# Kernel tuning notes

Hardware: AMD Instinct MI355X
Metric: run time of the kernel (lower is better)

The kernel has to match this reference:

```python
"""Hybrid decoder layer: post-norm DeepNorm macaron block whose token-mixing sub-layer runs two parallel branches
(sliding-window GQA with attention sinks, and a Mamba-2 SSD mixer) on the same normalised input, merged Griffin-style by
per-channel sigmoid gates, then one output projection.

Inputs : x (BATCH, SEQ, D_MODEL) float32 plus per-layer parameters stacked along a leading DEPTH axis.
Output : (BATCH, SEQ, D_MODEL).
"""
import math
import jax, jax.numpy as jnp
from jax import lax

D_MODEL = 1024
BATCH = 2
SEQ = 8192
DEPTH = 1

N_Q_HEADS = 16
N_KV_HEADS = 4
HEAD_DIM = 64
WINDOW = 128
ATTN_BLOCK = 128
ATTN_Q = N_Q_HEADS * HEAD_DIM
ATTN_KV = N_KV_HEADS * HEAD_DIM
SSM_EXPAND = 2
D_INNER = SSM_EXPAND * D_MODEL
SSM_HEAD_DIM = 64
N_SSM_HEADS = D_INNER // SSM_HEAD_DIM
N_SSM_GROUPS = 4
HEADS_PER_GROUP = N_SSM_HEADS // N_SSM_GROUPS
D_STATE = 128
CONV_WIDTH = 4
CHUNK = 128
CONV_DIM = D_INNER + 2 * N_SSM_GROUPS * D_STATE
OFF_Q = 0
OFF_K = OFF_Q + ATTN_Q
OFF_V = OFF_K + ATTN_KV
OFF_Z = OFF_V + ATTN_KV
OFF_XBC = OFF_Z + D_INNER
OFF_DT = OFF_XBC + CONV_DIM
OFF_GA = OFF_DT + N_SSM_HEADS
OFF_GS = OFF_GA + D_MODEL
D_IN_PROJ = OFF_GS + D_MODEL
D_FF = 2816
FFN_RES_WEIGHT = 0.5
LN_EPS = 1e-5
RMS_EPS = 1e-5
DEEPNORM_ALPHA = (2.0 * DEPTH) ** 0.25
DEEPNORM_BETA = (8.0 * DEPTH) ** -0.25


def layer_norm(x, g, b):
    xf = x.astype(jnp.float32)
    mu = jnp.mean(xf, axis=-1, keepdims=True)
    var = jnp.mean(jnp.square(xf - mu), axis=-1, keepdims=True)
    y = (xf - mu) * lax.rsqrt(var + LN_EPS)
    return (y * g.astype(jnp.float32) + b.astype(jnp.float32)).astype(x.dtype)


def swiglu(x, w_gate, w_up, w_down):
    return (jax.nn.silu(x @ w_gate) * (x @ w_up)) @ w_down


def causal_depthwise_conv(u, w, b):
    y = lax.conv_general_dilated(u, w[:, None, :], window_strides=(1,), padding=[(CONV_WIDTH - 1, 0)],
                                 dimension_numbers=("NWC", "WIO", "NWC"), feature_group_count=u.shape[-1])
    return y + b


def sliding_window_sink_attention(q, k, v, sinks):
    b, s = q.shape[0], q.shape[1]
    nb = s // ATTN_BLOCK
    rep = N_Q_HEADS // N_KV_HEADS
    qb = q.reshape(b, nb, ATTN_BLOCK, N_KV_HEADS, rep, HEAD_DIM)
    kb = k.reshape(b, nb, ATTN_BLOCK, N_KV_HEADS, HEAD_DIM)
    vb = v.reshape(b, nb, ATTN_BLOCK, N_KV_HEADS, HEAD_DIM)

    def with_prev(t):
        prev = jnp.pad(t, ((0, 0), (1, 0), (0, 0), (0, 0), (0, 0)))[:, :-1]
        return jnp.concatenate([prev, t], axis=2)

    kk, vv = with_prev(kb), with_prev(vb)
    scores = jnp.einsum("bnqgrd,bnkgd->bngrqk", qb, kk).astype(jnp.float32) * (HEAD_DIM ** -0.5)
    qi = jnp.arange(ATTN_BLOCK)[:, None] + ATTN_BLOCK
    kj = jnp.arange(2 * ATTN_BLOCK)[None, :]
    diff = qi - kj
    band = (diff >= 0) & (diff < WINDOW)
    in_cur = jnp.arange(2 * ATTN_BLOCK) >= ATTN_BLOCK
    mask = band[None] & ((jnp.arange(nb)[:, None, None] > 0) | in_cur[None, None, :])
    scores = jnp.where(mask[None, :, None, None], scores, -jnp.inf)
    sink = sinks.astype(jnp.float32).reshape(N_KV_HEADS, rep)[None, None, :, :, None, None]
    sink = jnp.broadcast_to(sink, scores.shape[:-1] + (1,))
    probs = jax.nn.softmax(jnp.concatenate([scores, sink], axis=-1), axis=-1)[..., :-1]
    out = jnp.einsum("bngrqk,bnkgd->bnqgrd", probs.astype(v.dtype), vv)
    return out.reshape(b, s, ATTN_Q)


def segsum_exp(a):
    t = a.shape[-1]
    rep = jnp.broadcast_to(a[..., None], a.shape + (t,))
    strict = jnp.tril(jnp.ones((t, t), dtype=bool), -1)
    cs = jnp.cumsum(jnp.where(strict, rep, 0.0), axis=-2)
    incl = jnp.tril(jnp.ones((t, t), dtype=bool), 0)
    return jnp.exp(jnp.where(incl, cs, -jnp.inf))


def ssd_chunked(x, dt, A, B, C):
    b, L = x.shape[0], x.shape[1]
    nc = L // CHUNK
    G, K, P, N = N_SSM_GROUPS, HEADS_PER_GROUP, SSM_HEAD_DIM, D_STATE
    xdt = (x * dt[..., None]).reshape(b, nc, CHUNK, G, K, P)
    dA = (dt * A).reshape(b, nc, CHUNK, G, K).transpose(0, 1, 3, 4, 2)
    Bc = B.reshape(b, nc, CHUNK, G, N)
    Cc = C.reshape(b, nc, CHUNK, G, N)
    A_cum = jnp.cumsum(dA, axis=-1)
    Lmat = segsum_exp(dA)
    CB = jnp.einsum("bclgn,bcsgn->bcgls", Cc, Bc)
    y_diag = jnp.einsum("bcgls,bcgkls,bcsgkp->bclgkp", CB, Lmat, xdt)
    decay_states = jnp.exp(A_cum[..., -1:] - A_cum)
    states = jnp.einsum("bclgn,bcgkl,bclgkp->bcgkpn", Bc, decay_states, xdt)
    chunk_decay = jnp.exp(A_cum[..., -1])

    def step(h, inp):
        s_c, d_c = inp
        return d_c[..., None, None] * h + s_c, h

    h0 = jnp.zeros((b, G, K, P, N), dtype=x.dtype)
    _, prev = lax.scan(step, h0, (jnp.moveaxis(states, 1, 0), jnp.moveaxis(chunk_decay, 1, 0)))
    prev = jnp.moveaxis(prev, 0, 1)
    y_off = jnp.einsum("bclgn,bcgkpn,bcgkl->bclgkp", Cc, prev, jnp.exp(A_cum))
    return (y_diag + y_off).reshape(b, L, G, K, P)


def ssd_branch(z, xbc, dt_raw, conv_w, conv_b, dt_bias, a_log, d_skip, norm_w):
    b, L = z.shape[0], z.shape[1]
    xbc = jax.nn.silu(causal_depthwise_conv(xbc, conv_w, conv_b))
    xs = xbc[..., :D_INNER]
    Bs = xbc[..., D_INNER:D_INNER + N_SSM_GROUPS * D_STATE].reshape(b, L, N_SSM_GROUPS, D_STATE)
    Cs = xbc[..., D_INNER + N_SSM_GROUPS * D_STATE:].reshape(b, L, N_SSM_GROUPS, D_STATE)
    xh = xs.astype(jnp.float32).reshape(b, L, N_SSM_GROUPS, HEADS_PER_GROUP, SSM_HEAD_DIM)
    dt = jax.nn.softplus(dt_raw.astype(jnp.float32) + dt_bias.astype(jnp.float32))
    dt = dt.reshape(b, L, N_SSM_GROUPS, HEADS_PER_GROUP)
    A = -jnp.exp(a_log.astype(jnp.float32)).reshape(N_SSM_GROUPS, HEADS_PER_GROUP)
    y = ssd_chunked(xh, dt, A, Bs.astype(jnp.float32), Cs.astype(jnp.float32))
    y = y + d_skip.astype(jnp.float32).reshape(N_SSM_GROUPS, HEADS_PER_GROUP)[..., None] * xh
    u = (y.reshape(b, L, D_INNER) * jax.nn.silu(z.astype(jnp.float32))).reshape(b, L, N_SSM_GROUPS, -1)
    u = u * lax.rsqrt(jnp.mean(jnp.square(u), axis=-1, keepdims=True) + RMS_EPS)
    u = u.reshape(b, L, D_INNER) * norm_w.astype(jnp.float32)
    return u.astype(z.dtype)


def hybrid_mixer(h, w_in, conv_w, conv_b, dt_bias, a_log, d_skip, ssm_norm_w, sinks, w_attn_branch, w_ssm_branch, w_out):
    b, s = h.shape[0], h.shape[1]
    proj = h @ w_in
    q = proj[..., OFF_Q:OFF_K].reshape(b, s, N_Q_HEADS, HEAD_DIM)
    k = proj[..., OFF_K:OFF_V].reshape(b, s, N_KV_HEADS, HEAD_DIM)
    v = proj[..., OFF_V:OFF_Z].reshape(b, s, N_KV_HEADS, HEAD_DIM)
    z = proj[..., OFF_Z:OFF_XBC]
    xbc = proj[..., OFF_XBC:OFF_DT]
    dt_raw = proj[..., OFF_DT:OFF_GA]
    gate_attn = jax.nn.sigmoid(proj[..., OFF_GA:OFF_GS])
    gate_ssm = jax.nn.sigmoid(proj[..., OFF_GS:])
    y_attn = sliding_window_sink_attention(q, k, v, sinks) @ w_attn_branch
    y_ssm = ssd_branch(z, xbc, dt_raw, conv_w, conv_b, dt_bias, a_log, d_skip, ssm_norm_w) @ w_ssm_branch
    merged = gate_attn * y_attn + gate_ssm * y_ssm
    return merged @ w_out


def _normal(k, shape, scale):
    return jax.random.normal(k, shape, jnp.float32) * scale


def setup_inputs(seed: int = 0) -> dict:
    key = jax.random.key(seed)
    ks = jax.random.split(key, 32)
    ffn_in = D_MODEL ** -0.5
    ffn_out = (D_FF ** -0.5) * DEEPNORM_BETA
    u = jax.random.uniform(ks[10], (DEPTH, N_SSM_HEADS), jnp.float32)
    dt0 = jnp.exp(u * (math.log(0.1) - math.log(0.001)) + math.log(0.001))
    dt_bias = dt0 + jnp.log(-jnp.expm1(-dt0))
    return {
        "x": jax.random.normal(ks[0], (BATCH, SEQ, D_MODEL), jnp.float32),
        "ffn1_w_gate": _normal(ks[1], (DEPTH, D_MODEL, D_FF), ffn_in),
        "ffn1_w_up": _normal(ks[2], (DEPTH, D_MODEL, D_FF), ffn_in),
        "ffn1_w_down": _normal(ks[3], (DEPTH, D_FF, D_MODEL), ffn_out),
        "ln1_g": 1.0 + _normal(ks[4], (DEPTH, D_MODEL), 0.02),
        "ln1_b": _normal(ks[5], (DEPTH, D_MODEL), 0.02),
        "w_in": _normal(ks[6], (DEPTH, D_MODEL, D_IN_PROJ), D_MODEL ** -0.5),
        "conv_w": _normal(ks[7], (DEPTH, CONV_WIDTH, CONV_DIM), CONV_WIDTH ** -0.5),
        "conv_b": _normal(ks[8], (DEPTH, CONV_DIM), 0.02),
        "dt_bias": dt_bias,
        "a_log": jnp.log(jax.random.uniform(ks[11], (DEPTH, N_SSM_HEADS), jnp.float32, 1.0, 16.0)),
        "d_skip": 1.0 + _normal(ks[12], (DEPTH, N_SSM_HEADS), 0.02),
        "ssm_norm_w": 1.0 + _normal(ks[13], (DEPTH, D_INNER), 0.02),
        "sinks": _normal(ks[14], (DEPTH, N_Q_HEADS), 0.5),
        "w_attn_branch": _normal(ks[15], (DEPTH, ATTN_Q, D_MODEL), ATTN_Q ** -0.5),
        "w_ssm_branch": _normal(ks[16], (DEPTH, D_INNER, D_MODEL), D_INNER ** -0.5),
        "w_out": _normal(ks[17], (DEPTH, D_MODEL, D_MODEL), (D_MODEL ** -0.5) * DEEPNORM_BETA),
        "ln2_g": 1.0 + _normal(ks[18], (DEPTH, D_MODEL), 0.02),
        "ln2_b": _normal(ks[19], (DEPTH, D_MODEL), 0.02),
        "ffn2_w_gate": _normal(ks[20], (DEPTH, D_MODEL, D_FF), ffn_in),
        "ffn2_w_up": _normal(ks[21], (DEPTH, D_MODEL, D_FF), ffn_in),
        "ffn2_w_down": _normal(ks[22], (DEPTH, D_FF, D_MODEL), ffn_out),
        "ln3_g": 1.0 + _normal(ks[23], (DEPTH, D_MODEL), 0.02),
        "ln3_b": _normal(ks[24], (DEPTH, D_MODEL), 0.02),
    }


def reference(x, ffn1_w_gate, ffn1_w_up, ffn1_w_down, ln1_g, ln1_b, w_in, conv_w, conv_b, dt_bias, a_log, d_skip,
              ssm_norm_w, sinks, w_attn_branch, w_ssm_branch, w_out, ln2_g, ln2_b, ffn2_w_gate, ffn2_w_up,
              ffn2_w_down, ln3_g, ln3_b):
    for i in range(DEPTH):
        x = layer_norm(DEEPNORM_ALPHA * x + FFN_RES_WEIGHT * swiglu(x, ffn1_w_gate[i], ffn1_w_up[i], ffn1_w_down[i]),
                       ln1_g[i], ln1_b[i])
        mix = hybrid_mixer(x, w_in[i], conv_w[i], conv_b[i], dt_bias[i], a_log[i], d_skip[i], ssm_norm_w[i],
                           sinks[i], w_attn_branch[i], w_ssm_branch[i], w_out[i])
        x = layer_norm(DEEPNORM_ALPHA * x + mix, ln2_g[i], ln2_b[i])
        x = layer_norm(DEEPNORM_ALPHA * x + FFN_RES_WEIGHT * swiglu(x, ffn2_w_gate[i], ffn2_w_up[i], ffn2_w_down[i]),
                       ln3_g[i], ln3_b[i])
    return x
```

## Files before the change

kernel.hip:

```cpp
#include <hip/hip_runtime.h>
#include <hip/hip_cooperative_groups.h>
#include <cstdio>
#include <cstdint>
namespace cg = cooperative_groups;
namespace pg8 {
#define PG8_LAS __attribute__((address_space(3)))
typedef unsigned short bf16_t;
typedef short bf16x8 __attribute__((ext_vector_type(8)));
typedef float f32x4 __attribute__((ext_vector_type(4)));
typedef unsigned u32x4 __attribute__((ext_vector_type(4)));
constexpr int BM = 256, BK = 64, HALF = 128, HTB = HALF * BK * 2  , STAGE_BYTES = 8 * HTB, NXCD = 8, WGM = 8;

__host__ __device__ __forceinline__ int lds_byte(int r, int c) { const int st = (r >> 4) * 2 + (c >> 5), rr = r & 15, cc = c & 31, ob = rr * 64 + cc * 2; return st * 1024 + (ob ^ (((ob >> 9) & 1) << 5)); }
__host__ __device__ __forceinline__ void stage_rc(int b, int& R, int& C) { const int st = b / 1024, sb = b % 1024, swz = sb ^ (((sb >> 9) & 1) << 5); R = (st >> 1) * 16 + swz / 64; C = (st & 1) * 32 + (swz % 64) / 2; }
__host__ __device__ __forceinline__ int perm32(int rho) { const int n = rho >> 4, i = rho & 15; return 8 * (i >> 2) + 4 * n + (i & 3); }

struct Unit { int pm, pn; };
struct Gemm { const bf16_t* A; const bf16_t* Bt; int M, N, K, lda; };

struct StaticOrder {
    int nM, nN, nwg, G, c;
    __host__ __device__ void init(int M, int N, int G_, int c_) { nM = M / BM; nN = N / BM; nwg = nM * nN; G = G_; c = c_; }
    __host__ __device__ bool next(int i, Unit& u) const {
        const long L = (long)i * G + c; if (L >= nwg) return false;
// ... 218 lines not shown
typedef unsigned short bf16;
typedef float f32x4 __attribute__((ext_vector_type(4)));
typedef short bf16x8 __attribute__((ext_vector_type(8)));
typedef short bf16x4 __attribute__((ext_vector_type(4)));
typedef unsigned u32x4 __attribute__((ext_vector_type(4)));
typedef unsigned u32x2 __attribute__((ext_vector_type(2)));
using pg8::cvtpk; using pg8::bflo; using pg8::bfhi; using pg8::siluf_; using pg8::sigmoidf_;
constexpr int NWAVES = 8, NTHR = 512;
constexpr int M = 16384, MB = 8192, DMODEL = 1024, DFF = 2816;
constexpr int LDP = 8704;
constexpr int PC_Q = 0, PC_Z = 1024, PC_K = 3072, PC_V = 3328, PC_XBC = 3584, PC_GA = 6656, PC_GS = 7680;
constexpr int NPROJ = 8960;
constexpr float LN_EPS = 1e-5f, RMS_EPS = 1e-5f;
constexpr float ALPHA = 1.189207115002721f;
constexpr size_t MiB = 1u << 20;
constexpr size_t WS_CTL = 0, WS_DEC = 512 * 1024, WS_DT = 1 * MiB, WS_WGU = 2 * MiB, WS_WD = 13 * MiB, WS_WIN = 19 * MiB, WS_WCAT = 37 * MiB, WS_WOUT = 43 * MiB, WS_X1F = 45 * MiB, WS_BIG = 109 * MiB, WS_END = 245 * MiB;
constexpr size_t DO_XB = 0, DO_ST = 32 * MiB;
constexpr int LDS_BYTES = 147456;

#define LDS_WAIT() asm volatile("s_waitcnt lgkmcnt(0)" ::: "memory")
#define MFMA16(a, b, c) __builtin_amdgcn_mfma_f32_16x16x32_bf16((a), (b), (c), 0, 0, 0)

__device__ __forceinline__ float wave_sum(float v) {
#pragma unroll
    for (int o = 1; o < 64; o <<= 1) v += __shfl_xor(v, o);
    return v;
}
__device__ __forceinline__ void tr_item(const float* W, int ldw, int k0, int n0, bf16* WT, int ldt, int drow, int dcol, LAS float* scr, int lane) {
#pragma unroll 8
    for (int i = 0; i < 32; ++i) { const int kk = 2 * i + (lane >> 5); scr[kk * 33 + (lane & 31)] = W[(size_t)(k0 + kk) * ldw + n0 + (lane & 31)]; }
    LDS_WAIT(); asm volatile("" ::: "memory");
    const int c = lane & 7;
#pragma unroll
    for (int j = 0; j < 4; ++j) { const int n = (lane >> 3) + 8 * j; const LAS float* s = scr + (8 * c) * 33 + n;
        u32x4 o; o.x = cvtpk(s[0 * 33], s[1 * 33]); o.y = cvtpk(s[2 * 33], s[3 * 33]); o.z = cvtpk(s[4 * 33], s[5 * 33]); o.w = cvtpk(s[6 * 33], s[7 * 33]);
        *(u32x4*)(WT + (size_t)(drow + n) * ldt + dcol + 8 * c) = o; }
    LDS_WAIT(); asm volatile("" ::: "memory");
}
__device__ __forceinline__ int map_in(int n0) {
    if (n0 < 1024) return n0;
    if (n0 < 1280) return PC_K + (n0 - 1024);
    if (n0 < 1536) return PC_V + (n0 - 1280);
    if (n0 < 3584) return PC_Z + (n0 - 1536);
    if (n0 < 6656) return n0;
    if (n0 < 6688) return 8704 + (n0 - 6656);
    if (n0 < 7712) return PC_GA + (n0 - 6688);
    return PC_GS + (n0 - 7712);
}
__device__ __forceinline__ void ffn_weight_items(const float* wg, const float* wu, const float* wd, bf16* Wgu, bf16* Wd, LAS float* scr, int gw, int NGW, int lane) {
    constexpr int I_G = 16 * 88, I_D = 44 * 32;
    for (int it = gw; it < 2 * I_G + I_D; it += NGW) {
        int r = it;
        if (r < 2 * I_G) { const bool up = r >= I_G; if (up) r -= I_G; const int kb = r / 88, nb = r % 88, n0 = nb * 32;
            tr_item(up ? wu : wg, DFF, kb * 64, n0, Wgu, 1024, (n0 >> 7) * 256 + (n0 & 127) + (up ? 128 : 0), kb * 64, scr, lane); continue; }
        r -= 2 * I_G; { const int kb = r / 32, nb = r % 32; tr_item(wd, 1024, kb * 64, nb * 32, Wd, DFF, nb * 32, kb * 64, scr, lane); }
    }
}
__device__ __forceinline__ void ln_rows(const float* src, float* dstf, bf16* dstb, const float* g, const float* b, int nrows, int gw, int NGW, int lane) {
    f32x4 gv[4], bv[4];
#pragma unroll
    for (int j = 0; j < 4; ++j) { gv[j] = *((const f32x4*)g + lane + 64 * j); bv[j] = *((const f32x4*)b + lane + 64 * j); }
    for (int m = gw; m < nrows; m += NGW) {
        const f32x4* xr = (const f32x4*)(src + (size_t)m * 1024) + lane;
        f32x4 v[4]; float s = 0.f;
#pragma unroll
        for (int j = 0; j < 4; ++j) { v[j] = xr[64 * j]; s += (v[j].x + v[j].y) + (v[j].z + v[j].w); }
        const float mean = wave_sum(s) * (1.f / 1024.f); float s2 = 0.f;
#pragma unroll
        for (int j = 0; j < 4; ++j) { v[j] = v[j] - mean; s2 += (v[j].x * v[j].x + v[j].y * v[j].y) + (v[j].z * v[j].z + v[j].w * v[j].w); }
        const float rstd = 1.f / sqrtf(wave_sum(s2) * (1.f / 1024.f) + LN_EPS);
#pragma unroll
        for (int j = 0; j < 4; ++j) { const f32x4 y = v[j] * rstd * gv[j] + bv[j];
            if (dstf) *((f32x4*)(dstf + (size_t)m * 1024) + lane + 64 * j) = y;
            if (dstb) { u32x2 w; w.x = cvtpk(y.x, y.y); w.y = cvtpk(y.z, y.w); *((u32x2*)(dstb + (size_t)m * 1024) + lane + 64 * j) = w; } }
    }
}
struct ConvW { f32x4 w[4][2]; f32x4 b[2]; };
__device__ __forceinline__ void conv_load_w(ConvW& cw, const float* conv_w, const float* conv_b, int xch) {
#pragma unroll
    for (int j = 0; j < 4; ++j) { cw.w[j][0] = *(const f32x4*)(conv_w + j * 3072 + xch); cw.w[j][1] = *(const f32x4*)(conv_w + j * 3072 + xch + 4); }
    cw.b[0] = *(const f32x4*)(conv_b + xch); cw.b[1] = *(const f32x4*)(conv_b + xch + 4);
}
__device__ __forceinline__ void conv8(const bf16* P, int row, int xch, const ConvW& cw, float (&o)[8]) {
    f32x4 a0 = cw.b[0], a1 = cw.b[1];
#pragma unroll
    for (int j = 0; j < 4; ++j) { const int r = row - 3 + j;
        if (r >= 0) { const u32x4 v = *(const u32x4*)(P + (size_t)r * LDP + PC_XBC + xch);
            a0[0] += cw.w[j][0][0] * bflo(v.x); a0[1] += cw.w[j][0][1] * bfhi(v.x); a0[2] += cw.w[j][0][2] * bflo(v.y); a0[3] += cw.w[j][0][3] * bfhi(v.y);
            a1[0] += cw.w[j][1][0] * bflo(v.z); a1[1] += cw.w[j][1][1] * bfhi(v.z); a1[2] += cw.w[j][1][2] * bflo(v.w); a1[3] += cw.w[j][1][3] * bfhi(v.w); } }
#pragma unroll
    for (int i = 0; i < 4; ++i) { o[i] = siluf_(a0[i]); o[4 + i] = siluf_(a1[i]); }
}
template <bool TR> __device__ __forceinline__ void conv_tile8(LAS unsigned char* dst, const bf16* P, int row0, int xch, int cgl, int lr,
                                                           const float* conv_w, const float* conv_b, const LAS float* sw) {
    ConvW cw; conv_load_w(cw, conv_w, conv_b, xch);
    u32x4 raw[11];
#pragma unroll
    for (int k = 0; k < 11; ++k) { const int r = row0 + lr * 8 - 3 + k; raw[k] = (r >= 0) ? *(const u32x4*)(P + (size_t)r * LDP + PC_XBC + xch) : (u32x4){0u, 0u, 0u, 0u}; }
    unsigned pk[8][2];
#pragma unroll
    for (int lp = 0; lp < 4; ++lp) { float o[2][8];
#pragma unroll
        for (int q = 0; q < 2; ++q) { f32x4 a0 = cw.b[0], a1 = cw.b[1];
#pragma unroll
            for (int j = 0; j < 4; ++j) { const u32x4 v = raw[2 * lp + q + j];
                a0[0] += cw.w[j][0][0] * bflo(v.x); a0[1] += cw.w[j][0][1] * bfhi(v.x); a0[2] += cw.w[j][0][2] * bflo(v.y); a0[3] += cw.w[j][0][3] * bfhi(v.y);
                a1[0] += cw.w[j][1][0] * bflo(v.z); a1[1] += cw.w[j][1][1] * bfhi(v.z); a1[2] += cw.w[j][1][2] * bflo(v.w); a1[3] += cw.w[j][1][3] * bfhi(v.w); }
            const float sc = sw ? sw[lr * 8 + 2 * lp + q] : 1.0f;
#pragma unroll
            for (int i = 0; i < 4; ++i) { o[q][i] = siluf_(a0[i]) * sc; o[q][4 + i] = siluf_(a1[i]) * sc; } }
        if (TR) {
#pragma unroll
            for (int e = 0; e < 8; ++e) pk[e][lp & 1] = cvtpk(o[0][e], o[1][e]);
            if (lp & 1) {
#pragma unroll
                for (int e = 0; e < 8; ++e) *(LAS u32x2*)(dst + (cgl * 8 + e) * 272 + lr * 16 + (lp >> 1) * 8) = (u32x2){pk[e][0], pk[e][1]}; }
        } else {
#pragma unroll
            for (int q = 0; q < 2; ++q) { u32x4 pw; pw.x = cvtpk(o[q][0], o[q][1]); pw.y = cvtpk(o[q][2], o[q][3]); pw.z = cvtpk(o[q][4], o[q][5]); pw.w = cvtpk(o[q][6], o[q][7]);
                *(LAS u32x4*)(dst + (lr * 8 + 2 * lp + q) * 272 + cgl * 16) = pw; } } }
}
__device__ __forceinline__ void chunk_decay(const float* dtbuf, int row0, int head, float bias, float Aneg, int lane, float& dt0, float& dt1, float& ac0, float& ac1) {
    float r0 = dtbuf[(size_t)(row0 + 2 * lane) * 32 + head] + bias, r1 = dtbuf[(size_t)(row0 + 2 * lane + 1) * 32 + head] + bias;
    dt0 = fmaxf(r0, 0.f) + log1pf(__expf(-fabsf(r0))); dt1 = fmaxf(r1, 0.f) + log1pf(__expf(-fabsf(r1)));
    const float a0 = dt0 * Aneg, a1 = dt1 * Aneg;
    float s = a0 + a1;
#pragma unroll
    for (int o = 1; o < 64; o <<= 1) { const float t = __shfl_up(s, o); if (lane >= o) s += t; }
    ac1 = s; ac0 = s - a1;
}

#define XB_TMO      128
#define XB_XCNT(j)  (256  + 64 * (j))
#define XB_XSUB(j)  (1280 + 64 * (j))
#define XB_XGEN(j)  (2304 + 64 * (j))
#define XB_TOP      3328
#define XB_TOPGEN   3392
#define XCD_BAR_WORDS 3456
#define XB_SPIN_CAP (1u << 18)

__device__ __forceinline__ unsigned xb_ld(unsigned* p)              { return __hip_atomic_load(p, __ATOMIC_RELAXED, __HIP_MEMORY_SCOPE_AGENT); }
__device__ __forceinline__ unsigned xb_add(unsigned* p, unsigned v) { return __hip_atomic_fetch_add(p, v, __ATOMIC_RELAXED, __HIP_MEMORY_SCOPE_AGENT); }
__device__ __forceinline__ unsigned xb_xcc_id() { return (unsigned)__builtin_amdgcn_s_getreg((3 << 11) | 20) & 0xFu; }
#define XB_SPIN(cond, bar) do { unsigned _sp = 0; while (cond) { __builtin_amdgcn_s_sleep(1); \
    if ((++_sp & 255u) == 0u) { if (xb_ld(&(bar)[XB_TMO])) break; if (_sp > XB_SPIN_CAP) { atomicAdd(&(bar)[XB_TMO], 1u); break; } } } } while (0)

struct XcdBarrier {
    unsigned* bar; unsigned x;
    volatile LAS unsigned* st;
};

__device__ __forceinline__ XcdBarrier xcd_barrier_post(unsigned* bar, volatile LAS unsigned* st) {
    XcdBarrier b; b.bar = bar; b.x = xb_xcc_id(); b.st = st;
    if (threadIdx.x == 0) (void)xb_add(&bar[XB_XCNT(b.x)], 1u);
    return b;
}
__device__ __forceinline__ void xcd_barrier_complete(unsigned* bar, unsigned x, unsigned& nloc, unsigned& nx) {
    const unsigned G = gridDim.x * gridDim.y * gridDim.z;
    unsigned sum, cnt, mine, sp = 0u;
    for (;;) {
        sum = 0u; cnt = 0u; mine = 0u;
#pragma unroll
        for (unsigned j = 0; j < 16; ++j) { const unsigned c = xb_ld(&bar[XB_XCNT(j)]); sum += c; cnt += (c > 0u) ? 1u : 0u; mine = (j == x) ? c : mine; }
        if (sum == G) break;
        __builtin_amdgcn_s_sleep(1);
        if ((++sp & 255u) == 0u) { if (xb_ld(&bar[XB_TMO])) break; if (sp > XB_SPIN_CAP) { atomicAdd(&bar[XB_TMO], 1u); break; } }
    }
    nloc = mine > 0u ? mine : 1u; nx = cnt > 0u ? cnt : 1u;
}

__device__ __forceinline__ void xcd_barrier(const XcdBarrier& b) {
    asm volatile("s_waitcnt vmcnt(0)" ::: "memory");
    __syncthreads();
    if (threadIdx.x == 0) {
        unsigned* bar = b.bar;
        __builtin_amdgcn_s_waitcnt(0);
        unsigned nloc = b.st[0], nx = b.st[1];
        if (nloc == 0u) { xcd_barrier_complete(bar, b.x, nloc, nx); b.st[0] = nloc; b.st[1] = nx; }
        const unsigned old = xb_add(&bar[XB_XSUB(b.x)], 1u);
        const unsigned gen = old / nloc;
        if (old + 1u == (gen + 1u) * nloc) {
            __builtin_amdgcn_fence(__ATOMIC_RELEASE, "agent");
            asm volatile("s_waitcnt vmcnt(0)" ::: "memory");
            const unsigned og = xb_add(&bar[XB_TOP], 1u);
            const unsigned tg = og / nx;
            if (og + 1u == (tg + 1u) * nx) xb_add(&bar[XB_TOPGEN], 1u);
            else XB_SPIN(xb_ld(&bar[XB_TOPGEN]) == tg, bar);
            __builtin_amdgcn_fence(__ATOMIC_ACQUIRE, "agent");
            xb_add(&bar[XB_XGEN(b.x)], 1u);
            asm volatile("s_waitcnt vmcnt(0)" ::: "memory");
        } else {
            XB_SPIN(xb_ld(&bar[XB_XGEN(b.x)]) == gen, bar);
            __builtin_amdgcn_fence(__ATOMIC_ACQUIRE, "agent");
            asm volatile("s_waitcnt vmcnt(0)" ::: "memory");
        }
    }
    __syncthreads();
}

constexpr int AT_QS = 0, AT_KS = 18432, AT_VT = 55296, AT_PS = 91136, AT_END = AT_PS + 8 * 16 * 336;
static_assert(AT_END <= 147456, "attention LDS");
__device__ __forceinline__ void attn_unit(LAS unsigned char* lds, bf16* P, int blk, int h, float sink, int tid_in) {
    int tid = tid_in; asm volatile("" : "+v"(tid));
    const int lane = tid & 63, w = __builtin_amdgcn_readfirstlane(tid >> 6), fr = lane & 15, kg = lane >> 4;
    const int row0 = blk * 128, g = h >> 2;
#pragma unroll
    for (int i = 0; i < 2; ++i) { const int idx = tid + 512 * i, r = idx >> 3, ch = idx & 7;
        const u32x4 v = *(const u32x4*)(P + (size_t)(row0 + r) * LDP + PC_Q + h * 64 + ch * 8); *(LAS u32x4*)(lds + AT_QS + r * 144 + ch * 16) = v; }
#pragma unroll
    for (int i = 0; i < 4; ++i) { const int idx = tid + 512 * i, kj = idx >> 3, ch = idx & 7; const int srow = (blk > 0) ? row0 - 128 + kj : row0 + (kj & 127);
        const u32x4 v = *(const u32x4*)(P + (size_t)srow * LDP + PC_K + g * 64 + ch * 8); *(LAS u32x4*)(lds + AT_KS + kj * 144 + ch * 16) = v; }
#pragma unroll
    for (int i = 0; i < 4; ++i) { const int idx = tid + 512 * i, kj = idx & 255, ch = idx >> 8; const int srow = (blk > 0) ? row0 - 128 + kj : row0 + (kj & 127);
        const u32x4 v = *(const u32x4*)(P + (size_t)srow * LDP + PC_V + g * 64 + ch * 8);
        LAS unsigned short* d = (LAS unsigned short*)(lds + AT_VT + (ch * 8) * 560 + kj * 2);
        d[0 * 280] = (unsigned short)(v.x & 0xffffu); d[1 * 280] = (unsigned short)(v.x >> 16); d[2 * 280] = (unsigned short)(v.y & 0xffffu); d[3 * 280] = (unsigned short)(v.y >> 16);
        d[4 * 280] = (unsigned short)(v.z & 0xffffu); d[5 * 280] = (unsigned short)(v.z >> 16); d[6 * 280] = (unsigned short)(v.w & 0xffffu); d[7 * 280] = (unsigned short)(v.w >> 16); }
    for (int idx = tid; idx < 64 * 12; idx += 512) { const int d = idx / 12, wv = idx % 12; *(LAS unsigned*)(lds + AT_VT + d * 560 + 512 + wv * 4) = 0u; }
    { const int row = lane >> 2, part = lane & 3; *(LAS u32x2*)(lds + AT_PS + w * 5376 + row * 336 + 288 + part * 8) = (u32x2){0u, 0u}; }
    __syncthreads();
    bf16x8 qf[2];
#pragma unroll
    for (int ks = 0; ks < 2; ++ks) qf[ks] = *(const LAS bf16x8*)(lds + AT_QS + (16 * w + fr) * 144 + (32 * ks + 8 * kg) * 2);
    f32x4 s[9];
#pragma unroll
    for (int ti = 0; ti < 9; ++ti) { const int t = w + ti; f32x4 acc = {0.f, 0.f, 0.f, 0.f};
#pragma unroll
        for (int ks = 0; ks < 2; ++ks) { const bf16x8 kf = *(const LAS bf16x8*)(lds + AT_KS + (16 * t + fr) * 144 + (32 * ks + 8 * kg) * 2); acc = MFMA16(kf, qf[ks], acc); }
        s[ti] = acc; }
    const int qi = 128 + 16 * w + fr; float mx = sink;
#pragma unroll
    for (int ti = 0; ti < 9; ++ti)
#pragma unroll
        for (int j = 0; j < 4; ++j) { const int kj = 16 * (w + ti) + 4 * kg + j, d = qi - kj; const bool valid = (d >= 0) && (d < 128) && (blk > 0 || kj >= 128);
            const float v = valid ? s[ti][j] * 0.125f : -INFINITY; s[ti][j] = v; mx = fmaxf(mx, v); }
    mx = fmaxf(mx, __shfl_xor(mx, 16)); mx = fmaxf(mx, __shfl_xor(mx, 32));
    float sum = 0.f;
#pragma unroll
    for (int ti = 0; ti < 9; ++ti) {
#pragma unroll
        for (int j = 0; j < 4; ++j) { const float p = __expf(s[ti][j] - mx); s[ti][j] = p; sum += p; }
        u32x2 pw; pw.x = cvtpk(s[ti][0], s[ti][1]); pw.y = cvtpk(s[ti][2], s[ti][3]);
        *(LAS u32x2*)(lds + AT_PS + w * 5376 + fr * 336 + (16 * ti + 4 * kg) * 2) = pw; }
    sum += __shfl_xor(sum, 16); sum += __shfl_xor(sum, 32);
    const float inv = 1.0f / (sum + __expf(sink - mx));
    LDS_WAIT(); asm volatile("" ::: "memory");
    f32x4 o[4];
#pragma unroll
    for (int dt = 0; dt < 4; ++dt) o[dt] = (f32x4){0.f, 0.f, 0.f, 0.f};
#pragma unroll
    for (int ks = 0; ks < 5; ++ks) { const bf16x8 pf = *(const LAS bf16x8*)(lds + AT_PS + w * 5376 + fr * 336 + (32 * ks + 8 * kg) * 2);
#pragma unroll
        for (int dt = 0; dt < 4; ++dt) { const bf16x8 vf = *(const LAS bf16x8*)(lds + AT_VT + (16 * dt + fr) * 560 + (16 * w + 32 * ks + 8 * kg) * 2); o[dt] = MFMA16(vf, pf, o[dt]); } }
    bf16* orow = P + (size_t)(row0 + 16 * w + fr) * LDP + PC_Q + h * 64 + 4 * kg;
#pragma unroll
    for (int dt = 0; dt < 4; ++dt) { u32x2 ow; ow.x = cvtpk(o[dt][0] * inv, o[dt][1] * inv); ow.y = cvtpk(o[dt][2] * inv, o[dt][3] * inv); *(u32x2*)(orow + 16 * dt) = ow; }
    __syncthreads();
}

constexpr int S1_BT = 0, S1_XW = 34816, S1_SW = 104448;
__device__ __forceinline__ void s1_unit(LAS unsigned char* lds, const bf16* P, const float* dtbuf, float* dec, bf16* states, int c, int g,
                                        const float* conv_w, const float* conv_b, const float* dt_bias, const float* a_log, int tid_in) {
    int tid = tid_in; asm volatile("" : "+v"(tid));
    const int lane = tid & 63, w = __builtin_amdgcn_readfirstlane(tid >> 6), fr = lane & 15, kg = lane >> 4;
    const int row0 = c * 128;
    { const int hh = 8 * g + w; const float Aneg = -__expf(a_log[hh]); float dt0, dt1, ac0, ac1;
      chunk_decay(dtbuf, row0, hh, dt_bias[hh], Aneg, lane, dt0, dt1, ac0, ac1);
      const float tot = __shfl(ac1, 63);
      LAS float* sw = (LAS float*)(lds + S1_SW) + w * 128;
      sw[2 * lane] = __expf(tot - ac0) * dt0; sw[2 * lane + 1] = __expf(tot - ac1) * dt1;
      if (lane == 63) dec[c * 32 + hh] = __expf(tot); }
    __syncthreads();
    if (tid < 256) { const int lr = tid & 15, cg = tid >> 4; conv_tile8<true>(lds + S1_BT, P, row0, 2048 + g * 128 + cg * 8, cg, lr, conv_w, conv_b, nullptr); }
#pragma unroll 1
    for (int half = 0; half < 2; ++half) {
        if (half) __syncthreads();
        { const int lr = tid & 15, cg = tid >> 4; conv_tile8<true>(lds + S1_XW, P, row0, g * 512 + half * 256 + cg * 8, cg, lr, conv_w, conv_b, (const LAS float*)(lds + S1_SW) + (half * 4 + (cg >> 3)) * 128); }
        __syncthreads();
        const int hl = w >> 1, ph = w & 1;
        f32x4 acc[2][8];
#pragma unroll
        for (int pt = 0; pt < 2; ++pt)
#pragma unroll
            for (int nt = 0; nt < 8; ++nt) acc[pt][nt] = (f32x4){0.f, 0.f, 0.f, 0.f};
#pragma unroll
        for (int ks = 0; ks < 4; ++ks) { bf16x8 xf[2];
#pragma unroll
            for (int pt = 0; pt < 2; ++pt) xf[pt] = *(const LAS bf16x8*)(lds + S1_XW + (hl * 64 + ph * 32 + 16 * pt + fr) * 272 + (32 * ks + 8 * kg) * 2);
#pragma unroll
            for (int nt = 0; nt < 8; ++nt) { const bf16x8 bfr = *(const LAS bf16x8*)(lds + S1_BT + (16 * nt + fr) * 272 + (32 * ks + 8 * kg) * 2);
#pragma unroll
                for (int pt = 0; pt < 2; ++pt) acc[pt][nt] = MFMA16(bfr, xf[pt], acc[pt][nt]); } }
        const int hh = 8 * g + half * 4 + hl;
#pragma unroll
        for (int pt = 0; pt < 2; ++pt) { bf16* sp = states + ((size_t)(c * 32 + hh) * 64 + ph * 32 + 16 * pt + fr) * 128 + 4 * kg;
#pragma unroll
            for (int nt = 0; nt < 8; ++nt) { u32x2 ow; ow.x = cvtpk(acc[pt][nt][0], acc[pt][nt][1]); ow.y = cvtpk(acc[pt][nt][2], acc[pt][nt][3]); *(u32x2*)(sp + 16 * nt) = ow; } }
    }
    __syncthreads();
}
__device__ __forceinline__ void scan_phase(bf16* states, const float* dec, int gtid, int nthr) {
    for (int e = gtid; e < 131072; e += nthr) { const int head = e >> 12; unsigned* p = (unsigned*)states + (size_t)head * 4096 + (e & 4095);
        float h0 = 0.f, h1 = 0.f;
#pragma unroll 8
        for (int c = 0; c < 64; ++c) { const float d = dec[c * 32 + head]; const unsigned v = p[(size_t)c * 131072]; p[(size_t)c * 131072] = cvtpk(h0, h1); h0 = d * h0 + bflo(v); h1 = d * h1 + bfhi(v); } }
}
constexpr int S3_CS = 0, S3_R = 34816, S3_AC = 104448, S3_DT = 108544;
__device__ __forceinline__ void s3_unit(LAS unsigned char* lds, bf16* P, const float* dtbuf, const bf16* states, int c, int g,
                                        const float* conv_w, const float* conv_b, const float* dt_bias, const float* a_log, const float* d_skip, const float* norm_w, int tid_in) {
    int tid = tid_in; asm volatile("" : "+v"(tid));
    const int lane = tid & 63, w = __builtin_amdgcn_readfirstlane(tid >> 6), fr = lane & 15, kg = lane >> 4;
    const int row0 = c * 128;
    { const int hh = 8 * g + w; const float Aneg = -__expf(a_log[hh]); float dt0, dt1, ac0, ac1;
      chunk_decay(dtbuf, row0, hh, dt_bias[hh], Aneg, lane, dt0, dt1, ac0, ac1);
      LAS float* ac = (LAS float*)(lds + S3_AC) + w * 128; LAS float* dv = (LAS float*)(lds + S3_DT) + w * 128;
      ac[2 * lane] = ac0; ac[2 * lane + 1] = ac1; dv[2 * lane] = dt0; dv[2 * lane + 1] = dt1; }
    { const int which = tid >> 8, t2 = tid & 255, cg = t2 & 15, lr = t2 >> 4;
      conv_tile8<false>(lds + (which ? S3_R : S3_CS), P, row0, (which ? 2048 : 2560) + g * 128 + cg * 8, cg, lr, conv_w, conv_b, nullptr); }
    __syncthreads();
    f32x4 cb[8];
    { bf16x8 cf[4];
#pragma unroll
    for (int ks = 0; ks < 4; ++ks) cf[ks] = *(const LAS bf16x8*)(lds + S3_CS + (16 * w + fr) * 272 + (32 * ks + 8 * kg) * 2);
#pragma unroll
    for (int ts = 0; ts < 8; ++ts) { f32x4 acc = {0.f, 0.f, 0.f, 0.f};
        if (ts <= w) {
#pragma unroll
            for (int ks = 0; ks < 4; ++ks) { const bf16x8 bfr = *(const LAS bf16x8*)(lds + S3_R + (16 * ts + fr) * 272 + (32 * ks + 8 * kg) * 2); acc = MFMA16(bfr, cf[ks], acc); } }
        cb[ts] = acc; } }
    asm volatile("" ::: "memory");
    float ssq[4] = {0.f, 0.f, 0.f, 0.f};
    const int lme = 16 * w + fr;
#pragma unroll 1
    for (int hidx = 0; hidx < 8; ++hidx) {
        if ((hidx & 3) == 0) {
            __syncthreads();
            { const int half = hidx >> 2, lr = tid & 15, cg = tid >> 4; conv_tile8<true>(lds + S3_R, P, row0, g * 512 + half * 256 + cg * 8, cg, lr, conv_w, conv_b, nullptr); }
            __syncthreads();
        }
        const int hl = hidx & 3, hh = 8 * g + hidx;
        const LAS float* ac = (const LAS float*)(lds + S3_AC) + hidx * 128; const LAS float* dv = (const LAS float*)(lds + S3_DT) + hidx * 128;
        const float acl = ac[lme];
        f32x4 accD[4], accO[4];
#pragma unroll
        for (int pt = 0; pt < 4; ++pt) { accD[pt] = (f32x4){0.f, 0.f, 0.f, 0.f}; accO[pt] = (f32x4){0.f, 0.f, 0.f, 0.f}; }
#pragma unroll
        for (int ks = 0; ks < 4; ++ks) {
            if (2 * ks <= w) { float mv[8];
#pragma unroll
                for (int tsub = 0; tsub < 2; ++tsub) { const int ts = 2 * ks + tsub; const f32x4 as = *(const LAS f32x4*)(ac + 16 * ts + 4 * kg), ds = *(const LAS f32x4*)(dv + 16 * ts + 4 * kg);
#pragma unroll
                    for (int j = 0; j < 4; ++j) { const int sidx = 16 * ts + 4 * kg + j; mv[4 * tsub + j] = (sidx <= lme) ? cb[ts][j] * __expf(acl - as[j]) * ds[j] : 0.f; } }
                u32x4 mw; mw.x = cvtpk(mv[0], mv[1]); mw.y = cvtpk(mv[2], mv[3]); mw.z = cvtpk(mv[4], mv[5]); mw.w = cvtpk(mv[6], mv[7]);
                const bf16x8 mf = __builtin_bit_cast(bf16x8, mw);
#pragma unroll
                for (int pt = 0; pt < 4; ++pt) { const int chan = hl * 64 + 16 * pt + fr;
                    const u32x2 lo = *(const LAS u32x2*)(lds + S3_R + chan * 272 + (32 * ks + 4 * kg) * 2), hi = *(const LAS u32x2*)(lds + S3_R + chan * 272 + (32 * ks + 16 + 4 * kg) * 2);
                    const u32x4 xw = {lo.x, lo.y, hi.x, hi.y}; accD[pt] = MFMA16(mf, __builtin_bit_cast(bf16x8, xw), accD[pt]); } } }
        { bf16x8 cf2[4];
#pragma unroll
          for (int ks = 0; ks < 4; ++ks) cf2[ks] = *(const LAS bf16x8*)(lds + S3_CS + (16 * w + fr) * 272 + (32 * ks + 8 * kg) * 2);
#pragma unroll
        for (int pt = 0; pt < 4; ++pt) { const bf16* pp = states + ((size_t)(c * 32 + hh) * 64 + 16 * pt + fr) * 128 + 8 * kg;
#pragma unroll
            for (int ks = 0; ks < 4; ++ks) { const bf16x8 pf = *(const bf16x8*)(pp + 32 * ks); accO[pt] = MFMA16(cf2[ks], pf, accO[pt]); }
            asm volatile("" ::: "memory"); } }
        const f32x4 al = *(const LAS f32x4*)(ac + 16 * w + 4 * kg); f32x4 ea;
#pragma unroll
        for (int j = 0; j < 4; ++j) ea[j] = __expf(al[j]);
        const float Dh = d_skip[hh];
#pragma unroll
        for (int pt = 0; pt < 4; ++pt) { const u32x2 xv = *(const LAS u32x2*)(lds + S3_R + (hl * 64 + 16 * pt + fr) * 272 + (16 * w + 4 * kg) * 2);
            const float xs[4] = {bflo(xv.x), bfhi(xv.x), bflo(xv.y), bfhi(xv.y)};
            bf16* zp = P + (size_t)(row0 + 16 * w + 4 * kg) * LDP + PC_Z + hh * 64 + 16 * pt + fr;
#pragma unroll
            for (int j = 0; j < 4; ++j) { const float y = accD[pt][j] + ea[j] * accO[pt][j] + Dh * xs[j]; const float z = __uint_as_float((unsigned)zp[(size_t)j * LDP] << 16);
                const unsigned ub = cvtpk(y * siluf_(z), 0.f) & 0xffffu; const float ur = __uint_as_float(ub << 16); ssq[j] += ur * ur; zp[(size_t)j * LDP] = (bf16)ub; } }
    }
    float rs[4];
#pragma unroll
    for (int j = 0; j < 4; ++j) { float v = ssq[j]; v += __shfl_xor(v, 1); v += __shfl_xor(v, 2); v += __shfl_xor(v, 4); v += __shfl_xor(v, 8); rs[j] = 1.0f / sqrtf(v * (1.0f / 512.0f) + RMS_EPS); }
#pragma unroll 1
    for (int hidx = 0; hidx < 8; ++hidx)
#pragma unroll
        for (int pt = 0; pt < 4; ++pt) { const int col = (8 * g + hidx) * 64 + 16 * pt + fr; const float nw = norm_w[col];
            bf16* up = P + (size_t)(row0 + 16 * w + 4 * kg) * LDP + PC_Z + col;
#pragma unroll
            for (int j = 0; j < 4; ++j) { const float u = __uint_as_float((unsigned)up[(size_t)j * LDP] << 16); up[(size_t)j * LDP] = (bf16)(cvtpk(u * rs[j] * nw, 0.f) & 0xffffu); } }
    __syncthreads();
}
typedef __attribute__((address_space(4))) const char* kptr_t;
typedef void* vp_t; typedef __attribute__((address_space(4))) const vp_t* kpp_t;
#define KARG_PTR(off) ({ kptr_t kp_ = (kptr_t)__builtin_amdgcn_kernarg_segment_ptr(); asm volatile("" : "+s"(kp_)); *(kpp_t)(kp_ + (off)); })
#define IN(i) ((const float*)KARG_PTR(8 * (i)))
#define OUTP ((float*)KARG_PTR(192))
#define WSP ((unsigned char*)KARG_PTR(200))
#define Wgu ((bf16*)(WSP + WS_WGU))
#define Wd ((bf16*)(WSP + WS_WD))
#define Win ((bf16*)(WSP + WS_WIN))
#define Wcat ((bf16*)(WSP + WS_WCAT))
#define Wout ((bf16*)(WSP + WS_WOUT))
#define x1f ((float*)(WSP + WS_X1F))
#define big ((bf16*)(WSP + WS_BIG))
#define dtbuf ((float*)(WSP + WS_DT))
#define dec ((float*)(WSP + WS_DEC))
#define xb ((bf16*)((unsigned char*)OUTP + DO_XB))
#define states ((bf16*)((unsigned char*)OUTP + DO_ST))
struct Args { const float* in[24]; float* out; unsigned char* ws; };
__global__ void __launch_bounds__(NTHR, 2) mega_fwd(Args a) {
    extern __shared__ __attribute__((aligned(16))) unsigned char lds_raw[];
    LAS unsigned char* lds = (LAS unsigned char*)lds_raw;
    cg::grid_group grid = cg::this_grid();
    const int G = gridDim.x, bid = blockIdx.x, NGW = G * NWAVES, nthr = G * NTHR;
#define TID_FRESH() ({ int t_ = threadIdx.x; asm volatile("" : "+v"(t_)); t_; })
#define PHASE_IDS const int tid = TID_FRESH(); const int lane = tid & 63, wave = __builtin_amdgcn_readfirstlane(tid >> 6), gw = bid * NWAVES + wave, gtid = bid * NTHR + tid; (void)lane; (void)gw; (void)gtid; LAS float* scr = (LAS float*)(lds + wave * 16384); (void)scr;
    volatile LAS unsigned* MISC = (volatile LAS unsigned*)(lds + LDS_BYTES - 64);
    if (threadIdx.x < 16) MISC[threadIdx.x] = 0u;
    __syncthreads();
    (void)xcd_barrier_post((unsigned*)(WSP + WS_CTL), MISC + 8);
#define GRID_BAR() do { XcdBarrier b_; b_.bar = (unsigned*)(WSP + WS_CTL); b_.x = xb_xcc_id(); b_.st = (volatile LAS unsigned*)(lds + LDS_BYTES - 64) + 8; xcd_barrier(b_); } while (0)

    { PHASE_IDS
    ffn_weight_items(IN(1), IN(2), IN(3), Wgu, Wd, scr, gw, NGW, lane);
    for (int it = gw; it < 16 * 273; it += NGW) { const int kb = it / 273, nb = it % 273, n0 = nb * 32; tr_item(IN(6), 8736, kb * 64, n0, Win, 1024, map_in(n0), kb * 64, scr, lane); }
    for (int it = gw; it < 512 + 1024 + 512; it += NGW) { int r = it;
        if (r < 512) { tr_item(IN(14), 1024, (r >> 5) * 64, (r & 31) * 32, Wcat, 1024, (r & 31) * 32, (r >> 5) * 64, scr, lane); continue; } r -= 512;
        if (r < 1024) { tr_item(IN(15), 1024, (r >> 5) * 64, (r & 31) * 32, Wcat + (size_t)1024 * 1024, 2048, (r & 31) * 32, (r >> 5) * 64, scr, lane); continue; } r -= 1024;
        tr_item(IN(16), 1024, (r >> 5) * 64, (r & 31) * 32, Wout, 1024, (r & 31) * 32, (r >> 5) * 64, scr, lane); }
    for (int i = gtid; i < 224 * 1024 / 8; i += nthr) *((u32x4*)(Win + (size_t)8736 * 1024) + i) = (u32x4){0u, 0u, 0u, 0u};
    { const float* xin = IN(0); bf16* xbo = xb;
    for (int i = gtid; i < M * 1024 / 8; i += nthr) { const f32x4 v0 = *((const f32x4*)xin + 2 * (size_t)i), v1 = *((const f32x4*)xin + 2 * (size_t)i + 1);
        u32x4 o; o.x = cvtpk(v0.x, v0.y); o.y = cvtpk(v0.z, v0.w); o.z = cvtpk(v1.x, v1.y); o.w = cvtpk(v1.z, v1.w); *((u32x4*)xbo + i) = o; } } }
    grid.sync();
#ifndef SKIP_GEMM1
    { pg8::Gemm g{xb, Wgu, M, 2 * DFF, 1024, 1024}; pg8::StaticOrder S; S.init(M, 2 * DFF, G, bid); pg8::EpiSwiGLU E{0, big, DFF};
      pg8::gemm_phase<pg8::EpiSwiGLU, pg8::StaticOrder, true, true>(lds, g, S, E); }
#endif
    GRID_BAR();
#ifndef SKIP_GEMM2
    { pg8::Gemm g{big, Wd, M, 1024, DFF, DFF}; pg8::StaticOrder S; S.init(M, 1024, G, bid); pg8::EpiResid E{0, IN(0), x1f, 1024, ALPHA, 0.5f};
      pg8::gemm_phase<pg8::EpiResid, pg8::StaticOrder, true, true>(lds, g, S, E); }
#endif
    GRID_BAR();
    { PHASE_IDS ln_rows(x1f, x1f, xb, IN(4), IN(5), M, gw, NGW, lane); }
    GRID_BAR();
#pragma unroll 1
    for (int b = 0; b < 2; ++b) {
#ifndef SKIP_GEMM3
        { pg8::Gemm g{xb + (size_t)b * MB * 1024, Win, MB, NPROJ, 1024, 1024}; pg8::StaticOrder S; S.init(MB, NPROJ, G, bid); pg8::EpiInProj E{0, big, LDP, dtbuf};
          pg8::gemm_phase<pg8::EpiInProj, pg8::StaticOrder, true, true>(lds, g, S, E); }
#endif
        GRID_BAR();
#ifndef SKIP_S1
        for (int u = bid; u < 256; u += G) s1_unit(lds, big, dtbuf, dec, states, u >> 2, u & 3, IN(7), IN(8), IN(9), IN(10), threadIdx.x);
#endif
#ifndef SKIP_ATTN
        for (int u = bid; u < 1024; u += G) attn_unit(lds, big, u >> 4, u & 15, IN(13)[u & 15], threadIdx.x);
#endif
        GRID_BAR();
        { PHASE_IDS scan_phase(states, dec, gtid, nthr); }
        GRID_BAR();
#ifndef SKIP_S3
        for (int u = bid; u < 256; u += G) s3_unit(lds, big, dtbuf, states, u >> 2, u & 3, IN(7), IN(8), IN(9), IN(10), IN(11), IN(12), threadIdx.x);
#endif
        GRID_BAR();
#ifndef SKIP_G4
        { pg8::Gemm g{big + PC_Q, Wcat, MB, 1024, 1024, LDP}; pg8::StaticOrder S; S.init(MB, 1024, G, bid); pg8::EpiGate<0> E{0, big + PC_GA, LDP, PC_GS - PC_GA, nullptr, 0};
          pg8::gemm_phase<pg8::EpiGate<0>, pg8::StaticOrder, true, true>(lds, g, S, E); }
        { pg8::Gemm g{big + PC_Z, Wcat + (size_t)1024 * 1024, MB, 1024, 2048, LDP}; pg8::StaticOrder S; S.init(MB, 1024, G, bid); pg8::EpiGate<1> E{0, big + PC_GA, LDP, PC_GS - PC_GA, xb + (size_t)b * MB * 1024, 1024};
          pg8::gemm_phase<pg8::EpiGate<1>, pg8::StaticOrder, true, true>(lds, g, S, E); }
#endif
        GRID_BAR();
    }
    { pg8::Gemm g{xb, Wout, M, 1024, 1024, 1024}; pg8::StaticOrder S; S.init(M, 1024, G, bid); pg8::EpiResid E{0, x1f, x1f, 1024, ALPHA, 1.0f};
      pg8::gemm_phase<pg8::EpiResid, pg8::StaticOrder, true, true>(lds, g, S, E); }
    GRID_BAR();
    { PHASE_IDS ffn_weight_items(IN(19), IN(20), IN(21), Wgu, Wd, scr, gw, NGW, lane);
      ln_rows(x1f, x1f, xb, IN(17), IN(18), M, gw, NGW, lane); }
    GRID_BAR();
#ifndef SKIP_GEMM5
    { pg8::Gemm g{xb, Wgu, M, 2 * DFF, 1024, 1024}; pg8::StaticOrder S; S.init(M, 2 * DFF, G, bid); pg8::EpiSwiGLU E{0, big, DFF};
      pg8::gemm_phase<pg8::EpiSwiGLU, pg8::StaticOrder, true, true>(lds, g, S, E); }
#endif
    GRID_BAR();
#ifndef SKIP_GEMM6
    { pg8::Gemm g{big, Wd, M, 1024, DFF, DFF}; pg8::StaticOrder S; S.init(M, 1024, G, bid); pg8::EpiResid E{0, x1f, OUTP, 1024, ALPHA, 0.5f};
      pg8::gemm_phase<pg8::EpiResid, pg8::StaticOrder, true, true>(lds, g, S, E); }
#endif
    GRID_BAR();
    { PHASE_IDS ln_rows(OUTP, OUTP, nullptr, IN(22), IN(23), M, gw, NGW, lane); }
}

#undef Wgu
#undef Wd
#undef Win
#undef Wcat
#undef Wout
#undef x1f
#undef big
#undef dtbuf
#undef dec
#undef xb
#undef states
extern "C" void kernel_launch(void* const* d_in, const int* in_sizes, int n_in, void* d_out, int out_size, void* d_ws, size_t ws_size, hipStream_t stream) {
    static int grid = 0;
    if (grid == 0) {
        if (n_in != 24 || out_size != M * 1024 || ws_size < WS_END) { fprintf(stderr, "kernel_launch: unexpected shapes (n_in %d out %d ws %zu)\n", n_in, out_size, ws_size); grid = -1; return; }
        int dev = 0, cus = 0, per_cu = 0;
        (void)hipGetDevice(&dev); (void)hipDeviceGetAttribute(&cus, hipDeviceAttributeMultiprocessorCount, dev);
        (void)hipFuncSetAttribute((const void*)mega_fwd, hipFuncAttributeMaxDynamicSharedMemorySize, LDS_BYTES);
        (void)hipOccupancyMaxActiveBlocksPerMultiprocessor(&per_cu, (const void*)mega_fwd, NTHR, LDS_BYTES);
        if (per_cu < 1) per_cu = 1;
        grid = cus * per_cu; if (grid > 256) grid = 256;
        (void)hipGetLastError();
    }
    if (grid < 0) return;
    if (hipMemsetAsync((char*)d_ws + WS_CTL, 0, 65536, stream) != hipSuccess) { fprintf(stderr, "memset failed\n"); return; }
    Args a{};
    for (int i = 0; i < 24; ++i) a.in[i] = (const float*)d_in[i];
    a.out = (float*)d_out; a.ws = (unsigned char*)d_ws;
    void* args[] = {&a};
    hipError_t e = hipLaunchCooperativeKernel((const void*)mega_fwd, dim3(grid), dim3(NTHR), args, LDS_BYTES, stream);
    if (e != hipSuccess) fprintf(stderr, "cooperative launch failed: %s (grid %d)\n", hipGetErrorString(e), grid);
}
```

Baseline: 1.617 ms.

## Overlap weight transposes with in-proj GEMM and vectorize SSD output epilogue

The Wcat/Wout and second-FFN weight transposes move out of their serial phases. Blocks with index 96 and above now run them right after the in-projection GEMM, so they overlap the grid's GEMM and S1/attention work instead of sitting on the critical path. The S3 epilogue swaps MFMA operand order so each lane holds contiguous channels of one row. That allows vectorized z loads and u stores, a scalar sum of squares reduced with two shuffles, and vectorized norm_w loads. The scan loop unroll factor is also raised from 8 to 32. The overlap can lengthen the in-proj phase on those blocks, and correctness depends on the scratch buffer and weight buffers not being in use at that point.

```diff
diff --git a/kernel.hip b/kernel.hip
--- a/kernel.hip
+++ b/kernel.hip
@@ -544,7 +544,7 @@
 __device__ __forceinline__ void scan_phase(bf16* states, const float* dec, int gtid, int nthr) {
     for (int e = gtid; e < 131072; e += nthr) { const int head = e >> 12; unsigned* p = (unsigned*)states + (size_t)head * 4096 + (e & 4095);
         float h0 = 0.f, h1 = 0.f;
-#pragma unroll 8
+#pragma unroll 32
         for (int c = 0; c < 64; ++c) { const float d = dec[c * 32 + head]; const unsigned v = p[(size_t)c * 131072]; p[(size_t)c * 131072] = cvtpk(h0, h1); h0 = d * h0 + bflo(v); h1 = d * h1 + bfhi(v); } }
 }
 constexpr int S3_CS = 0, S3_R = 34816, S3_AC = 104448, S3_DT = 108544;
@@ -571,7 +571,7 @@
             for (int ks = 0; ks < 4; ++ks) { const bf16x8 bfr = *(const LAS bf16x8*)(lds + S3_R + (16 * ts + fr) * 272 + (32 * ks + 8 * kg) * 2); acc = MFMA16(bfr, cf[ks], acc); } }
         cb[ts] = acc; } }
     asm volatile("" ::: "memory");
-    float ssq[4] = {0.f, 0.f, 0.f, 0.f};
+    float ssq = 0.f;
     const int lme = 16 * w + fr;
 #pragma unroll 1
     for (int hidx = 0; hidx < 8; ++hidx) {
@@ -598,37 +598,35 @@
 #pragma unroll
                 for (int pt = 0; pt < 4; ++pt) { const int chan = hl * 64 + 16 * pt + fr;
                     const u32x2 lo = *(const LAS u32x2*)(lds + S3_R + chan * 272 + (32 * ks + 4 * kg) * 2), hi = *(const LAS u32x2*)(lds + S3_R + chan * 272 + (32 * ks + 16 + 4 * kg) * 2);
-                    const u32x4 xw = {lo.x, lo.y, hi.x, hi.y}; accD[pt] = MFMA16(mf, __builtin_bit_cast(bf16x8, xw), accD[pt]); } } }
+                    const u32x4 xw = {lo.x, lo.y, hi.x, hi.y}; accD[pt] = MFMA16(__builtin_bit_cast(bf16x8, xw), mf, accD[pt]); } } }
         { bf16x8 cf2[4];
 #pragma unroll
           for (int ks = 0; ks < 4; ++ks) cf2[ks] = *(const LAS bf16x8*)(lds + S3_CS + (16 * w + fr) * 272 + (32 * ks + 8 * kg) * 2);
 #pragma unroll
         for (int pt = 0; pt < 4; ++pt) { const bf16* pp = states + ((size_t)(c * 32 + hh) * 64 + 16 * pt + fr) * 128 + 8 * kg;
 #pragma unroll
-            for (int ks = 0; ks < 4; ++ks) { const bf16x8 pf = *(const bf16x8*)(pp + 32 * ks); accO[pt] = MFMA16(cf2[ks], pf, accO[pt]); }
+            for (int ks = 0; ks < 4; ++ks) { const bf16x8 pf = *(const bf16x8*)(pp + 32 * ks); accO[pt] = MFMA16(pf, cf2[ks], accO[pt]); }
             asm volatile("" ::: "memory"); } }
-        const f32x4 al = *(const LAS f32x4*)(ac + 16 * w + 4 * kg); f32x4 ea;
-#pragma unroll
-        for (int j = 0; j < 4; ++j) ea[j] = __expf(al[j]);
-        const float Dh = d_skip[hh];
-#pragma unroll
-        for (int pt = 0; pt < 4; ++pt) { const u32x2 xv = *(const LAS u32x2*)(lds + S3_R + (hl * 64 + 16 * pt + fr) * 272 + (16 * w + 4 * kg) * 2);
-            const float xs[4] = {bflo(xv.x), bfhi(xv.x), bflo(xv.y), bfhi(xv.y)};
-            bf16* zp = P + (size_t)(row0 + 16 * w + 4 * kg) * LDP + PC_Z + hh * 64 + 16 * pt + fr;
-#pragma unroll
-            for (int j = 0; j < 4; ++j) { const float y = accD[pt][j] + ea[j] * accO[pt][j] + Dh * xs[j]; const float z = __uint_as_float((unsigned)zp[(size_t)j * LDP] << 16);
-                const unsigned ub = cvtpk(y * siluf_(z), 0.f) & 0xffffu; const float ur = __uint_as_float(ub << 16); ssq[j] += ur * ur; zp[(size_t)j * LDP] = (bf16)ub; } }
-    }
-    float rs[4];
-#pragma unroll
-    for (int j = 0; j < 4; ++j) { float v = ssq[j]; v += __shfl_xor(v, 1); v += __shfl_xor(v, 2); v += __shfl_xor(v, 4); v += __shfl_xor(v, 8); rs[j] = 1.0f / sqrtf(v * (1.0f / 512.0f) + RMS_EPS); }
+        const float ea = __expf(acl), Dh = d_skip[hh];
+#pragma unroll
+        for (int pt = 0; pt < 4; ++pt) { const int p0 = 16 * pt + 4 * kg;
+            bf16* zp = P + (size_t)(row0 + lme) * LDP + PC_Z + hh * 64 + p0; const u32x2 zv = *(const u32x2*)zp;
+            const float zs[4] = {bflo(zv.x), bfhi(zv.x), bflo(zv.y), bfhi(zv.y)}; float uu[4];
+#pragma unroll
+            for (int j = 0; j < 4; ++j) { const float xs = __uint_as_float((unsigned)(*(const LAS unsigned short*)(lds + S3_R + (hl * 64 + p0 + j) * 272 + lme * 2)) << 16);
+                uu[j] = (accD[pt][j] + ea * accO[pt][j] + Dh * xs) * siluf_(zs[j]); }
+            u32x2 uw; uw.x = cvtpk(uu[0], uu[1]); uw.y = cvtpk(uu[2], uu[3]);
+            ssq += bflo(uw.x) * bflo(uw.x) + bfhi(uw.x) * bfhi(uw.x) + bflo(uw.y) * bflo(uw.y) + bfhi(uw.y) * bfhi(uw.y);
+            *(u32x2*)zp = uw; }
+    }
+    ssq += __shfl_xor(ssq, 16); ssq += __shfl_xor(ssq, 32);
+    const float rs = 1.0f / sqrtf(ssq * (1.0f / 512.0f) + RMS_EPS);
 #pragma unroll 1
     for (int hidx = 0; hidx < 8; ++hidx)
 #pragma unroll
-        for (int pt = 0; pt < 4; ++pt) { const int col = (8 * g + hidx) * 64 + 16 * pt + fr; const float nw = norm_w[col];
-            bf16* up = P + (size_t)(row0 + 16 * w + 4 * kg) * LDP + PC_Z + col;
-#pragma unroll
-            for (int j = 0; j < 4; ++j) { const float u = __uint_as_float((unsigned)up[(size_t)j * LDP] << 16); up[(size_t)j * LDP] = (bf16)(cvtpk(u * rs[j] * nw, 0.f) & 0xffffu); } }
+        for (int pt = 0; pt < 4; ++pt) { const int col = (8 * g + hidx) * 64 + 16 * pt + 4 * kg; const f32x4 nw = *(const f32x4*)(norm_w + col);
+            bf16* up = P + (size_t)(row0 + lme) * LDP + PC_Z + col; const u32x2 uv = *(const u32x2*)up;
+            u32x2 ow; ow.x = cvtpk(bflo(uv.x) * rs * nw[0], bfhi(uv.x) * rs * nw[1]); ow.y = cvtpk(bflo(uv.y) * rs * nw[2], bfhi(uv.y) * rs * nw[3]); *(u32x2*)up = ow; }
     __syncthreads();
 }
 typedef __attribute__((address_space(4))) const char* kptr_t;
@@ -665,10 +663,6 @@
     { PHASE_IDS
     ffn_weight_items(IN(1), IN(2), IN(3), Wgu, Wd, scr, gw, NGW, lane);
     for (int it = gw; it < 16 * 273; it += NGW) { const int kb = it / 273, nb = it % 273, n0 = nb * 32; tr_item(IN(6), 8736, kb * 64, n0, Win, 1024, map_in(n0), kb * 64, scr, lane); }
-    for (int it = gw; it < 512 + 1024 + 512; it += NGW) { int r = it;
-        if (r < 512) { tr_item(IN(14), 1024, (r >> 5) * 64, (r & 31) * 32, Wcat, 1024, (r & 31) * 32, (r >> 5) * 64, scr, lane); continue; } r -= 512;
-        if (r < 1024) { tr_item(IN(15), 1024, (r >> 5) * 64, (r & 31) * 32, Wcat + (size_t)1024 * 1024, 2048, (r & 31) * 32, (r >> 5) * 64, scr, lane); continue; } r -= 1024;
-        tr_item(IN(16), 1024, (r >> 5) * 64, (r & 31) * 32, Wout, 1024, (r & 31) * 32, (r >> 5) * 64, scr, lane); }
     for (int i = gtid; i < 224 * 1024 / 8; i += nthr) *((u32x4*)(Win + (size_t)8736 * 1024) + i) = (u32x4){0u, 0u, 0u, 0u};
     { const float* xin = IN(0); bf16* xbo = xb;
     for (int i = gtid; i < M * 1024 / 8; i += nthr) { const f32x4 v0 = *((const f32x4*)xin + 2 * (size_t)i), v1 = *((const f32x4*)xin + 2 * (size_t)i + 1);
@@ -692,6 +686,13 @@
         { pg8::Gemm g{xb + (size_t)b * MB * 1024, Win, MB, NPROJ, 1024, 1024}; pg8::StaticOrder S; S.init(MB, NPROJ, G, bid); pg8::EpiInProj E{0, big, LDP, dtbuf};
           pg8::gemm_phase<pg8::EpiInProj, pg8::StaticOrder, true, true>(lds, g, S, E); }
 #endif
+        if (bid >= 96) { PHASE_IDS const int gw2 = (bid - 96) * NWAVES + wave, NGW2 = (G - 96) * NWAVES;
+            if (b == 0) {
+    for (int it = gw2; it < 512 + 1024 + 512; it += NGW2) { int r = it;
+                if (r < 512) { tr_item(IN(14), 1024, (r >> 5) * 64, (r & 31) * 32, Wcat, 1024, (r & 31) * 32, (r >> 5) * 64, scr, lane); continue; } r -= 512;
+                if (r < 1024) { tr_item(IN(15), 1024, (r >> 5) * 64, (r & 31) * 32, Wcat + (size_t)1024 * 1024, 2048, (r & 31) * 32, (r >> 5) * 64, scr, lane); continue; } r -= 1024;
+                tr_item(IN(16), 1024, (r >> 5) * 64, (r & 31) * 32, Wout, 1024, (r & 31) * 32, (r >> 5) * 64, scr, lane); }
+            } else ffn_weight_items(IN(19), IN(20), IN(21), Wgu, Wd, scr, gw2, NGW2, lane); }
         GRID_BAR();
 #ifndef SKIP_S1
         for (int u = bid; u < 256; u += G) s1_unit(lds, big, dtbuf, dec, states, u >> 2, u & 3, IN(7), IN(8), IN(9), IN(10), threadIdx.x);
@@ -717,8 +718,7 @@
     { pg8::Gemm g{xb, Wout, M, 1024, 1024, 1024}; pg8::StaticOrder S; S.init(M, 1024, G, bid); pg8::EpiResid E{0, x1f, x1f, 1024, ALPHA, 1.0f};
       pg8::gemm_phase<pg8::EpiResid, pg8::StaticOrder, true, true>(lds, g, S, E); }
     GRID_BAR();
-    { PHASE_IDS ffn_weight_items(IN(19), IN(20), IN(21), Wgu, Wd, scr, gw, NGW, lane);
-      ln_rows(x1f, x1f, xb, IN(17), IN(18), M, gw, NGW, lane); }
+    { PHASE_IDS ln_rows(x1f, x1f, xb, IN(17), IN(18), M, gw, NGW, lane); }
     GRID_BAR();
 #ifndef SKIP_GEMM5
     { pg8::Gemm g{xb, Wgu, M, 2 * DFF, 1024, 1024}; pg8::StaticOrder S; S.init(M, 2 * DFF, G, bid); pg8::EpiSwiGLU E{0, big, DFF};
```

After: 1.596 ms. No clear change (-1.3%).
